# Performance work log

Hardware: AMD Instinct MI355X
Metric: run time of the kernel (lower is better)

## Reference

```python
import math
import numpy as np
import jax
import jax.numpy as jnp
from jax import lax

D_MODEL = 1024
BATCH = 2
SEQ = 8192
DEPTH = 2

CTX_LEN = 256
GRID_W = 64
N_EVEN = (DEPTH + 1) // 2
N_ODD = DEPTH // 2

SSD_HEADS = 16
SSD_HEAD_DIM = 64
SSD_WIDTH = SSD_HEADS * SSD_HEAD_DIM
SSD_GROUPS = 2
SSD_STATE = 128
SSD_CHUNK = 128
CONV_K = 5
CONV_CH = SSD_WIDTH + 2 * SSD_GROUPS * SSD_STATE

GLA_HEADS = 4
GLA_KEY_DIM = 128
GLA_VAL_DIM = 256
GLA_K = GLA_HEADS * GLA_KEY_DIM
GLA_V = GLA_HEADS * GLA_VAL_DIM
GLA_RANK = 16
GLA_GATE_NORMALIZER = 16.0
GLA_CHUNK = 64

E_SPLITS = (SSD_WIDTH, CONV_CH, 2 * SSD_HEADS, GLA_K, GLA_K, GLA_V, GLA_V, 2 * GLA_RANK)
E_IN = SSD_WIDTH + CONV_CH + 2 * SSD_HEADS + 2 * GLA_K + 2 * GLA_V + 2 * GLA_RANK
E_MIX = SSD_WIDTH + GLA_V

ATT_HEADS = 16
ATT_KV_HEADS = 4
ATT_GROUP = ATT_HEADS // ATT_KV_HEADS
ATT_HEAD_DIM = 128
ATT_W = ATT_HEADS * ATT_HEAD_DIM
ATT_KV_W = ATT_KV_HEADS * ATT_HEAD_DIM
WINDOW = 128
ATT_BLOCK = 128
ROPE_BASE = 10000.0
ROPE_FREQS = ATT_HEAD_DIM // 4
O_IN = 2 * ATT_KV_W + 2 * ATT_W
NORM_EPS = 1e-6


def rms_norm(t, g):
    tf = t.astype(jnp.float32)
    y = tf * lax.rsqrt(jnp.mean(tf * tf, axis=-1, keepdims=True) + NORM_EPS)
    return (y * g.astype(jnp.float32)).astype(t.dtype)


def split_cols(t, sizes):
    idx = np.cumsum(np.array(sizes))[:-1].tolist()
    return jnp.split(t, idx, axis=-1)


def _flip(t):
    return jnp.flip(t, axis=1)


def adaln(cvec, w, b):
    mod = (jnp.dot(jax.nn.silu(cvec), w) + b)[:, None, :]
    return jnp.split(mod, 3, axis=-1)


def centered_dwconv(t, w, b):
    half = (w.shape[0] - 1) // 2
    out = lax.conv_general_dilated(t, w.astype(t.dtype)[:, None, :], window_strides=(1,), padding=[(half, half)],
                                   dimension_numbers=('NWC', 'WIO', 'NWC'), feature_group_count=t.shape[-1])
    return out + b.astype(t.dtype)


def ssd_scan(xs, dt, a, bm, cm, init):
    bsz, seq, _, hd = xs.shape
    T = SSD_CHUNK
    nc = seq // T
    G, R, N = SSD_GROUPS, SSD_HEADS // SSD_GROUPS, SSD_STATE
    xdt = (xs * dt[..., None]).reshape(bsz, nc, T, G, R, hd)
    cs = jnp.cumsum((dt * a).reshape(bsz, nc, T, G, R), axis=2)
    bm = bm.reshape(bsz, nc, T, G, N)
    cm = cm.reshape(bsz, nc, T, G, N)
    incl = jnp.tril(jnp.ones((T, T), bool))[:, :, None, None]
    seg = jnp.exp(jnp.where(incl, cs[:, :, :, None] - cs[:, :, None, :], -jnp.inf))
    cb = jnp.einsum('bcign,bcjgn->bcijg', cm, bm)
    y_diag = jnp.einsum('bcijg,bcijgr,bcjgrp->bcigrp', cb, seg, xdt)
    u = jnp.einsum('bctgn,bctgr,bctgrp->bcgrpn', bm, jnp.exp(cs[:, :, -1:] - cs), xdt)
    chunk_decay = jnp.exp(cs[:, :, -1])

    def step(state, inp):
        d, uc = inp
        return d[..., None, None] * state + uc, state

    final, starts = lax.scan(step, init, (jnp.moveaxis(chunk_decay, 1, 0), jnp.moveaxis(u, 1, 0)))
    starts = jnp.moveaxis(starts, 0, 1)
    y_off = jnp.einsum('bcign,bcigr,bcgrpn->bcigrp', cm, jnp.exp(cs), starts)
    return (y_diag + y_off).reshape(bsz, seq, SSD_HEADS, hd), final


def ssd_mixer(z, xbc, dt_raw, conv_w, conv_b, dt_bias, a_log, d_skip, norm_g, init):
    bsz, seq, _ = z.shape
    xbc = jax.nn.silu(centered_dwconv(xbc, conv_w, conv_b))
    xs, bm, cm = split_cols(xbc, (SSD_WIDTH, SSD_GROUPS * SSD_STATE, SSD_GROUPS * SSD_STATE))
    xs = xs.reshape(bsz, seq, SSD_HEADS, SSD_HEAD_DIM)
    bm = bm.reshape(bsz, seq, SSD_GROUPS, SSD_STATE)
    cm = cm.reshape(bsz, seq, SSD_GROUPS, SSD_STATE)
    dt = jax.nn.softplus(dt_raw.reshape(bsz, seq, 2, SSD_HEADS) + dt_bias.astype(jnp.float32))
    a = -jnp.exp(a_log.astype(jnp.float32))
    y_f, fin_f = ssd_scan(xs, dt[:, :, 0], a[0], bm, cm, init[0])
    y_b, fin_b = ssd_scan(_flip(xs), _flip(dt[:, :, 1]), a[1], _flip(bm), _flip(cm), init[1])
    y = y_f + _flip(y_b) + d_skip.astype(jnp.float32)[:, None] * xs
    gsz = SSD_WIDTH // SSD_GROUPS
    y = y.reshape(bsz, seq, SSD_GROUPS, gsz) * jax.nn.silu(z).reshape(bsz, seq, SSD_GROUPS, gsz)
    y = rms_norm(y, norm_g.reshape(SSD_GROUPS, gsz))
    return y.reshape(bsz, seq, SSD_WIDTH), (fin_f, fin_b)


def gla_scan(q, k, v, lg, init):
    bsz, seq, nh, dk = q.shape
    dv = v.shape[-1]
    T = GLA_CHUNK
    nc = seq // T
    q = q.reshape(bsz, nc, T, nh, dk) * (dk ** -0.5)
    k = k.reshape(bsz, nc, T, nh, dk)
    v = v.reshape(bsz, nc, T, nh, dv)
    cs = jnp.cumsum(lg.reshape(bsz, nc, T, nh, dk), axis=2)
    q_dec = q * jnp.exp(cs)
    att = jnp.einsum('bcihd,bcjhd->bchij', q_dec, k * jnp.exp(-cs))
    att = jnp.where(jnp.tril(jnp.ones((T, T), bool)), att, 0.0)
    o_intra = jnp.einsum('bchij,bcjhe->bcihe', att, v)
    u = jnp.einsum('bcthd,bcthe->bchde', k * jnp.exp(cs[:, :, -1:] - cs), v)
    chunk_decay = jnp.exp(cs[:, :, -1])

    def step(state, inp):
        d, uc = inp
        return d[..., None] * state + uc, state

    final, starts = lax.scan(step, init, (jnp.moveaxis(chunk_decay, 1, 0), jnp.moveaxis(u, 1, 0)))
    starts = jnp.moveaxis(starts, 0, 1)
    o_inter = jnp.einsum('bcthd,bchde->bcthe', q_dec, starts)
    return (o_intra + o_inter).reshape(bsz, seq, nh, dv), final


def gla_mixer(q, k, v, g, g_lr, gate_w, gate_b, norm_g, init):
    bsz, seq, _ = q.shape
    lr = g_lr.reshape(bsz, seq, 2, GLA_RANK)
    logits = jnp.einsum('bldr,drk->bldk', lr, gate_w.astype(jnp.float32)) + gate_b.astype(jnp.float32)
    lg = (jax.nn.log_sigmoid(logits) / GLA_GATE_NORMALIZER).reshape(bsz, seq, 2, GLA_HEADS, GLA_KEY_DIM)
    qh = q.reshape(bsz, seq, GLA_HEADS, GLA_KEY_DIM)
    kh = k.reshape(bsz, seq, GLA_HEADS, GLA_KEY_DIM)
    vh = v.reshape(bsz, seq, GLA_HEADS, GLA_VAL_DIM)
    o_f, fin_f = gla_scan(qh, kh, vh, lg[:, :, 0], init[0])
    o_b, fin_b = gla_scan(_flip(qh), _flip(kh), _flip(vh), _flip(lg[:, :, 1]), init[1])
    o = rms_norm(o_f + _flip(o_b), norm_g.reshape(GLA_HEADS, GLA_VAL_DIM)).reshape(bsz, seq, GLA_V)
    return o * jax.nn.silu(g), (fin_f, fin_b)


def even_layer(x, xc, c, c_ctx, norm_g, mod_w, mod_b, w_in, conv_w, conv_b, dt_bias, a_log, d_skip,
               ssd_norm, gla_gate_w, gla_gate_b, gla_norm, w_out, update_ctx):
    f32 = jnp.float32

    def branch_inputs(stream, cvec):
        shift, scale, gate = adaln(cvec, mod_w, mod_b)
        h = rms_norm(stream, norm_g) * (1 + scale) + shift
        return [p.astype(f32) for p in split_cols(jnp.dot(h, w_in), E_SPLITS)], gate

    def mixers(parts, ssd_init, gla_init):
        z, xbc, dt_raw, q, k, v, g, g_lr = parts
        y_ssd, ssd_fin = ssd_mixer(z, xbc, dt_raw, conv_w, conv_b, dt_bias, a_log, d_skip, ssd_norm, ssd_init)
        y_gla, gla_fin = gla_mixer(q, k, v, g, g_lr, gla_gate_w, gla_gate_b, gla_norm, gla_init)
        return jnp.concatenate([y_ssd, y_gla], axis=-1), ssd_fin, gla_fin

    bsz = x.shape[0]
    ssd0 = jnp.zeros((bsz, SSD_GROUPS, SSD_HEADS // SSD_GROUPS, SSD_HEAD_DIM, SSD_STATE), f32)
    gla0 = jnp.zeros((bsz, GLA_HEADS, GLA_KEY_DIM, GLA_VAL_DIM), f32)
    ctx_parts, ctx_gate = branch_inputs(xc, c_ctx[None])
    y_c, ssd_fin, gla_fin = mixers(ctx_parts, (ssd0, ssd0), (gla0, gla0))
    lat_parts, lat_gate = branch_inputs(x, c)
    y, _, _ = mixers(lat_parts, ssd_fin, gla_fin)
    x = x + (lat_gate * jnp.dot(y, w_out)).astype(x.dtype)
    if update_ctx:
        xc = xc + (ctx_gate * jnp.dot(y_c, w_out)).astype(xc.dtype)
    return x, xc


def axial_rope_tables(seq):
    rows = seq // GRID_W
    row = jnp.repeat(jnp.arange(rows, dtype=jnp.float32), GRID_W)
    col = jnp.tile(jnp.arange(GRID_W, dtype=jnp.float32), rows)
    inv = 1.0 / (ROPE_BASE ** (jnp.arange(ROPE_FREQS, dtype=jnp.float32) / ROPE_FREQS))
    ang = jnp.stack([row[:, None] * inv, col[:, None] * inv], axis=1)
    return jnp.cos(ang), jnp.sin(ang)


def apply_axial_rope(t, cos, sin):
    bsz, seq, nh, dh = t.shape
    t = t.reshape(bsz, seq, nh, 2, 2, ROPE_FREQS)
    t1, t2 = t[..., 0, :], t[..., 1, :]
    cs = cos[None, :, None]
    sn = sin[None, :, None]
    return jnp.stack([t1 * cs - t2 * sn, t2 * cs + t1 * sn], axis=-2).reshape(bsz, seq, nh, dh)


def _heads(t, n):
    return t.reshape(t.shape[0], t.shape[1], n, ATT_HEAD_DIM)


def band_blocks(t, nb):
    tp = jnp.pad(t, ((0, 0), (ATT_BLOCK, ATT_BLOCK), (0, 0), (0, 0)))
    tp = tp.reshape(t.shape[0], nb + 2, ATT_BLOCK, t.shape[2], t.shape[3])
    return jnp.concatenate([tp[:, :-2], tp[:, 1:-1], tp[:, 2:]], axis=2)


def band_mask(nb, seq):
    qpos = jnp.arange(nb)[:, None] * ATT_BLOCK + jnp.arange(ATT_BLOCK)[None]
    kpos = (jnp.arange(nb)[:, None] - 1) * ATT_BLOCK + jnp.arange(3 * ATT_BLOCK)[None]
    inside = (kpos >= 0) & (kpos < seq)
    return (jnp.abs(qpos[:, :, None] - kpos[:, None, :]) <= WINDOW) & inside[:, None, :]


def attend_with_sink(qb, key_sets, sink):
    scores = []
    for k, _, mask in key_sets:
        spec = 'bnqhgd,bnkhd->bnhgqk' if k.ndim == 5 else 'bnqhgd,bkhd->bnhgqk'
        s = jnp.einsum(spec, qb, k)
        if mask is not None:
            s = jnp.where(mask[None, :, None, None], s, -jnp.inf)
        scores.append(s)
    sink_l = sink.reshape(ATT_KV_HEADS, ATT_GROUP)[None, None, :, :, None, None]
    m = sink_l
    for s in scores:
        m = jnp.maximum(m, jnp.max(s, axis=-1, keepdims=True))
    denom = jnp.exp(sink_l - m)[..., 0]
    out = 0.0
    for s, (_, v, _) in zip(scores, key_sets):
        p = jnp.exp(s - m)
        denom = denom + jnp.sum(p, axis=-1)
        spec = 'bnhgqk,bnkhd->bnqhgd' if v.ndim == 5 else 'bnhgqk,bkhd->bnqhgd'
        out = out + jnp.einsum(spec, p, v)
    return out / jnp.moveaxis(denom, -1, 2)[..., None]


def odd_layer(x, xc, c, c_ctx, norm_g, mod_w, mod_b, w_in, q_norm, k_norm, sink, w_out, update_ctx):
    f32 = jnp.float32
    bsz, seq, _ = x.shape
    n_ctx = xc.shape[1]
    scale = ATT_HEAD_DIM ** -0.5
# ... rest of the reference not shown
```

## Files before the change

kernel.hip:

```cpp
#include <hip/hip_runtime.h>
#include <hip/hip_cooperative_groups.h>
#include <stdint.h>
#include <math.h>
#include <cstdio>
namespace cg = cooperative_groups;
#ifndef PROBE_SKIP
#define PROBE_SKIP 0
#endif
#ifndef PROBE_MASK
#define PROBE_MASK 0u
#endif

typedef unsigned short bf16_t;
#define DEV __device__ __forceinline__

DEV float bf2f(bf16_t v) { return __uint_as_float(((unsigned)v) << 16); }
typedef float f32x2_t __attribute__((ext_vector_type(2))); typedef __bf16 bf16x2_t __attribute__((ext_vector_type(2)));
DEV unsigned pk2(float lo, float hi) { const f32x2_t v = {lo, hi}; const bf16x2_t b = __builtin_convertvector(v, bf16x2_t); return __builtin_bit_cast(unsigned, b); }
DEV bf16_t f2bf(float f) { return (bf16_t)(pk2(f, 0.f) & 0xffffu); }
DEV float fexp(float x) { return __builtin_amdgcn_exp2f(x * 1.4426950408889634f); }
DEV float siluf(float x) { return x / (1.f + fexp(-x)); }
DEV float silu_fast(float x) { return x * __builtin_amdgcn_rcpf(1.f + fexp(-x)); }
DEV float softplusf(float x) { return x > 20.f ? x : log1pf(fexp(x)); }
DEV float logsigmoidf(float x) { return fminf(x, 0.f) - log1pf(fexp(-fabsf(x))); }

constexpr int D = 1024, NB = 2, SEQ = 8192, CTXL = 256;
constexpr int ML = NB * SEQ;
constexpr int MC = NB * CTXL;
constexpr int MA = ML + MC;
constexpr int NCH = MA / 128;
constexpr int E_IN = 5696, O_IN = 5120, E_INP = 5888;
constexpr float EPS = 1e-6f;

constexpr size_t MiB = 1u << 20;
constexpr int CW_CSQ = 8192;
constexpr size_t WS_CTL = 0;
constexpr size_t WS_MOD = 1 * MiB;
constexpr size_t WS_ROPE = 1 * MiB + 128 * 1024;
constexpr size_t WS_SDEC = 1 * MiB + 256 * 1024;
constexpr size_t WS_GDEC = 1 * MiB + 384 * 1024;
constexpr size_t WS_W1T = 2 * MiB;
constexpr size_t WS_W2T = 14 * MiB;
constexpr size_t WS_W3T = 18 * MiB;
constexpr size_t WS_W4T = 28 * MiB;
constexpr size_t WS_Y0 = 32 * MiB;
constexpr size_t WS_Q0 = 98 * MiB;
constexpr size_t WS_K0 = WS_Q0 + 16 * MiB + 512 * 1024;
constexpr size_t WS_V0 = 131 * MiB;
constexpr size_t WS_DTLR = 164 * MiB;
constexpr size_t WS_XC1 = 168 * MiB + 512 * 1024;
constexpr size_t WS_XBC = 171 * MiB;
constexpr size_t WS_STATE = 171 * MiB;
constexpr size_t WS_TAIL = 237 * MiB;
constexpr size_t WS_H1 = 32 * MiB;
constexpr size_t WS_K1 = 65 * MiB;
constexpr size_t WS_V1 = 81 * MiB + 512 * 1024;
constexpr size_t WS_Q1 = 98 * MiB;
constexpr size_t WS_G1 = 171 * MiB;

DEV int row_vec(int row) { return row < ML ? (row / SEQ) : 2; }

namespace pg8 {
#define PG8_LAS __attribute__((address_space(3)))
typedef unsigned short bf16_t;
typedef short bf16x8 __attribute__((ext_vector_type(8)));
typedef float f32x4 __attribute__((ext_vector_type(4)));
typedef unsigned u32x4 __attribute__((ext_vector_type(4)));
constexpr int BM = 256, BK = 64, HALF = 128, HTB = HALF * BK * 2  , STAGE_BYTES = 8 * HTB, NXCD = 8, WGM = 8;

__host__ __device__ __forceinline__ int lds_byte(int r, int c) { const int st = (r >> 4) * 2 + (c >> 5), rr = r & 15, cc = c & 31, ob = rr * 64 + cc * 2; return st * 1024 + (ob ^ (((ob >> 9) & 1) << 5)); }
__host__ __device__ __forceinline__ void stage_rc(int b, int& R, int& C) { const int st = b / 1024, sb = b % 1024, swz = sb ^ (((sb >> 9) & 1) << 5); R = (st >> 1) * 16 + swz / 64; C = (st & 1) * 32 + (swz % 64) / 2; }
__host__ __device__ __forceinline__ int perm32(int rho) { const int n = rho >> 4, i = rho & 15; return 8 * (i >> 2) + 4 * n + (i & 3); }

struct Unit { int pm, pn; };
struct Gemm { const bf16_t* A; const bf16_t* Bt; int M, N, K; };

struct StaticOrder {
    int nM, nN, nwg, G, c;
    __host__ __device__ __forceinline__ void init(int M, int N, int G_, int c_) { nM = M / BM; nN = N / BM; nwg = nM * nN; G = G_; c = c_; }
    __host__ __device__ __forceinline__ bool next(int i, Unit& u) const {
        const long L = (long)i * G + c; if (L >= nwg) return false;
        int wgid = (int)L; { const int q = nwg / NXCD, r = nwg % NXCD, xcd = wgid % NXCD, off = wgid / NXCD; wgid = (xcd < r ? xcd * (q + 1) : r * (q + 1) + (xcd - r) * q) + off; }
        const int nig = WGM * nN, gid = wgid / nig, fm = gid * WGM, gsz = (nM - fm) < WGM ? (nM - fm) : WGM;
        u.pm = fm + ((wgid % nig) % gsz); u.pn = (wgid % nig) / gsz; return true;
    }
// ... 19 lines not shown
    static constexpr bool PERM = true, AFTER_DRAIN = false;
    bf16_t *Y0, *XBC, *Q0, *K0, *V0; float* DTLR;
    __device__ __forceinline__ void operator()(const f32x4 (&acc)[2][2][4][2], const Unit& u, int wr, int wc, int fr, int fq) const {
        const int pn = u.pn;
        if (pn == 22) {
            if (wc < 2) { const int row0 = u.pm * BM + wr * 64 + fr;
#pragma unroll
                for (int ai = 0; ai < 2; ++ai)
#pragma unroll
                    for (int m = 0; m < 4; ++m) { float* rp = DTLR + (size_t)(row0 + ai * HALF + m * 16) * 64 + wc * 32 + 8 * fq; *(f32x4*)rp = acc[ai][0][m][0]; *(f32x4*)(rp + 4) = acc[ai][0][m][1]; } }
            return;
        }
        bf16_t* base; int ld, colt; bool act = false;
        if (pn < 8) { base = Y0; ld = 2048; colt = pn * 256; act = true; }
        else if (pn < 14) { base = XBC; ld = 1536; colt = (pn - 8) * 256; }
        else if (pn < 16) { base = Q0; ld = 512; colt = (pn - 14) * 256; }
        else if (pn < 18) { base = K0; ld = 512; colt = (pn - 16) * 256; }
        else { base = V0; ld = 1024; colt = (pn - 18) * 256; }
        store_unit_bf16(acc, base, ld, colt, act, u, wr, wc, fr, fq);
    }
};
struct EpiProj1 {
    static constexpr bool PERM = true, AFTER_DRAIN = false;
    bf16_t *K1, *V1, *Q1, *G1; const float *qn, *kn, *rope; PG8_LAS float* part;
    __device__ __forceinline__ void operator()(const f32x4 (&acc)[2][2][4][2], const Unit& u, int wr, int wc, int fr, int fq) const {
        const int pn = u.pn; bf16_t* base; int ld, colt; bool act = false;
        if (pn < 2) { base = K1; ld = 512; colt = pn * 256; }
        else if (pn < 4) { base = V1; ld = 512; colt = (pn - 2) * 256; }
        else if (pn < 12) { base = Q1; ld = 2048; colt = (pn - 4) * 256; }
        else { base = G1; ld = 2048; colt = (pn - 12) * 256; act = true; }
        const bool isk = pn < 2, isq = pn >= 4 && pn < 12;
        if (!(isk || isq)) { store_unit_bf16(acc, base, ld, colt, act, u, wr, wc, fr, fq); return; }
#pragma unroll
        for (int ai = 0; ai < 2; ++ai)
#pragma unroll
            for (int m = 0; m < 4; ++m)
#pragma unroll
                for (int bj = 0; bj < 2; ++bj) { const f32x4 x0 = acc[ai][bj][m][0], x1 = acc[ai][bj][m][1];
                    float s = (x0[0] * x0[0] + x0[1] * x0[1]) + (x0[2] * x0[2] + x0[3] * x0[3]) + (x1[0] * x1[0] + x1[1] * x1[1]) + (x1[2] * x1[2] + x1[3] * x1[3]);
                    s += __shfl_xor(s, 16); s += __shfl_xor(s, 32);
                    if (fq == 0) part[(ai * HALF + wr * 64 + m * 16 + fr) * 8 + bj * 4 + wc] = s; }
        asm volatile("s_waitcnt lgkmcnt(0)" ::: "memory"); __builtin_amdgcn_s_barrier(); asm volatile("" ::: "memory");
        const int a = wc >> 1, f0 = 16 * (wc & 1) + 4 * fq;
        const float* gn = (isq ? qn : kn) + a * 64 + f0;
        const f32x4 g0 = *(const f32x4*)gn, g1 = *(const f32x4*)(gn + 32);
        const float osc = isq ? 0.08838834764831845f * 1.4426950408889634f : 1.f;
        const int col0 = colt + wc * 32 + 8 * fq;
        f32x4 w_[2][2][4][2];
#pragma unroll
// ... 23 lines not shown
                    for (int n = 0; n < 2; ++n) { w_[ai][bj][0][n] = w_[ai][bj][1][n]; w_[ai][bj][1][n] = w_[ai][bj][2][n]; w_[ai][bj][2][n] = w_[ai][bj][3][n]; }
        }
    }
};
struct EpiResid {
    static constexpr bool PERM = false, AFTER_DRAIN = false;
    const float* res; float* out; const float* mod; bool do_store;
    __device__ __forceinline__ void operator()(const f32x4 (&acc)[2][2][4][2], const Unit& u, int wr, int wc, int fr, int fq) const {
        const int b = (u.pm * BM) / 8192; const float* gate = mod + b * 3072 + 2048;
        const int col0 = u.pn * BM + wc * 32 + 4 * fq;
        f32x4 gv[2][2];
#pragma unroll
        for (int bj = 0; bj < 2; ++bj)
#pragma unroll
            for (int n = 0; n < 2; ++n) gv[bj][n] = *(const f32x4*)(gate + col0 + bj * HALF + n * 16);
#pragma unroll
        for (int ai = 0; ai < 2; ++ai)
#pragma unroll
            for (int m = 0; m < 4; ++m) { const size_t off = (size_t)(u.pm * BM + ai * HALF + wr * 64 + m * 16 + fr) * 1024 + col0;
#pragma unroll
                for (int bj = 0; bj < 2; ++bj)
#pragma unroll
                    for (int n = 0; n < 2; ++n) { const f32x4 r = *(const f32x4*)(res + off + bj * HALF + n * 16); const f32x4 ov_ = r + gv[bj][n] * acc[ai][bj][m][n]; if (do_store) *(f32x4*)(out + off + bj * HALF + n * 16) = ov_; } }
    }
};
template <class Epi, class Sched, bool ALIGN_EPI = false, bool SP2 = false, bool RS = false>
__device__ __forceinline__ void gemm_phase(PG8_LAS unsigned char* lds, const Gemm g, const Sched& S, const Epi& E, const PG8_LAS float* rs = nullptr) {
    const int tid = threadIdx.x, wid = __builtin_amdgcn_readfirstlane(tid >> 6), lane = tid & 63, wr = wid >> 2, wc = wid & 3, fr = lane & 15, fq = lane >> 4;
    const int K = g.K, nt = K / BK;
    unsigned voffA[2], voffB[2];
#pragma unroll
    for (int i = 0; i < 2; ++i) { int R, C; stage_rc(tid * 16 + i * 8192, R, C); const int Rb = Epi::PERM ? ((R & ~31) + perm32(R & 31)) : R;
        voffA[i] = (unsigned)(R * K + C) * 2u; voffB[i] = (unsigned)(Rb * K + C) * 2u; }
    const size_t kstep = (size_t)(BK * 2);
    const size_t hstep = (size_t)HALF * K * 2;
    const size_t tstep = 2 * hstep;
    const unsigned ldsw = (unsigned)wid * 1024u;
    const int aoff = lds_byte(wr * 64 + fr, fq * 8), boff = lds_byte(wc * 32 + fr, fq * 8);
#define PG8_SA(b, h) (((b) * 2 + (h)) * HTB)
#define PG8_SB(b, h) ((4 + (b) * 2 + (h)) * HTB)
#define PG8_STAGE(bufoff, gbase, voff) do { _Pragma("unroll") for (int _i = 0; _i < 2; ++_i) \
        __builtin_amdgcn_global_load_lds((const unsigned*)((const char*)(gbase) + (voff)[_i]), (PG8_LAS unsigned*)(lds + (bufoff) + ldsw + _i * 8192), 16, 0, 0); } while (0)
#define PG8_LDA(dst, b, h) do { _Pragma("unroll") for (int m = 0; m < 4; ++m) _Pragma("unroll") for (int k = 0; k < 2; ++k) dst[m][k] = *(const PG8_LAS bf16x8*)(lds + PG8_SA(b, h) + aoff + m * 2048 + k * 1024); } while (0)
#define PG8_LDB(dst, b, h) do { _Pragma("unroll") for (int n = 0; n < 2; ++n) _Pragma("unroll") for (int k = 0; k < 2; ++k) dst[n][k] = *(const PG8_LAS bf16x8*)(lds + PG8_SB(b, h) + boff + n * 2048 + k * 1024); } while (0)
#define PG8_MMA(ai, bj, At, Bt) do { __builtin_amdgcn_s_setprio(1); _Pragma("unroll") for (int m = 0; m < 4; ++m) _Pragma("unroll") for (int n = 0; n < 2; ++n) _Pragma("unroll") for (int k = 0; k < 2; ++k) \
        acc[ai][bj][m][n] = __builtin_amdgcn_mfma_f32_16x16x32_bf16(Bt[n][k], At[m][k], acc[ai][bj][m][n], 0, 0, 0); __builtin_amdgcn_s_setprio(0); } while (0)
// ... 113 lines not shown
constexpr int LDS_BYTES = 147456;
constexpr int MISC_OFF = 147456 - 128;

struct Params { const float* in[26]; float* out; unsigned char* ws; int ph_lo, ph_hi, rep, pad; };

DEV int virt_block() { const int G = (int)gridDim.x, b = (int)blockIdx.x; return (G % 8 == 0) ? (b % 8) * (G / 8) + b / 8 : b; }
DEV float wave_sum(float v) {
#pragma unroll
  for (int o = 1; o < 64; o <<= 1) v += __shfl_xor(v, o);
  return v;
}

DEV int w1_dest_row(int n) {
  if (n < 1024) return n;
  if (n < 2560) return 2048 + (n - 1024);
  if (n < 2592) return 5632 + (n - 2560);
  if (n < 3104) return 3584 + (n - 2592);
  if (n < 3616) return 4096 + (n - 3104);
  if (n < 4640) return 4608 + (n - 3616);
  if (n < 5664) return 1024 + (n - 4640);
  return n;
}
DEV int qk_pos(int d) { const int a = d >> 6, s = (d >> 5) & 1, f = d & 31; return 32 * (2 * a + (f >> 4)) + 8 * ((f >> 2) & 3) + 4 * s + (f & 3); }
DEV void transpose_item(const float* W, int K, int N, int k0, int n0, bf16_t* WT, int drow0, LAS float* scr, int lane, int headbase = -1, const float* kscale = nullptr) {
#pragma unroll 8
  for (int i = 0; i < 32; ++i) { const int kk = 2 * i + (lane >> 5); scr[kk * 33 + (lane & 31)] = W[(size_t)(k0 + kk) * N + n0 + (lane & 31)]; }
  LDS_WAIT(); asm volatile("" ::: "memory");
  const int c = lane & 7;
#pragma unroll
  for (int j = 0; j < 4; ++j) { const int n = (lane >> 3) + 8 * j; const LAS float* s = scr + (8 * c) * 33 + n;
    f32x4 k0s = {1.f, 1.f, 1.f, 1.f}, k1s = k0s; if (kscale) { k0s = *(const f32x4*)(kscale + k0 + 8 * c); k1s = *(const f32x4*)(kscale + k0 + 8 * c + 4); }
    v4u o; o.x = pk2(s[0 * 33] * k0s.x, s[1 * 33] * k0s.y); o.y = pk2(s[2 * 33] * k0s.z, s[3 * 33] * k0s.w); o.z = pk2(s[4 * 33] * k1s.x, s[5 * 33] * k1s.y); o.w = pk2(s[6 * 33] * k1s.z, s[7 * 33] * k1s.w);
    const int drow = headbase >= 0 ? headbase + qk_pos((n0 & 127) + n) : drow0 + n;
    *(v4u*)(WT + (size_t)drow * K + k0 + 8 * c) = o; }
  LDS_WAIT(); asm volatile("" ::: "memory");
}
DEV void prologue_phase(const Params& p, LAS unsigned char* lds) {
  const int tid = threadIdx.x, lane = tid & 63, wave = tid >> 6;
  unsigned char* ws = p.ws;
  float* MOD = (float*)(ws + WS_MOD);
  {
    LAS float* sc = (LAS float*)lds;
    LAS float* part = (LAS float*)(lds + 12288);
    for (int i = tid; i < 3072; i += 512) { const int v = i >> 10, k = i & 1023; const float cv = v < 2 ? p.in[1][v * 1024 + k] : p.in[3][k]; sc[i] = siluf(cv); }
    __syncthreads();
    for (int task = blockIdx.x; task < 192; task += gridDim.x) {
      const int l = task / 96, n0 = (task % 96) * 32; const float* w = l ? p.in[19] : p.in[5]; const float* bb = l ? p.in[20] : p.in[6];
      const int col = tid & 31, ks = tid >> 5;
      float a0 = 0.f, a1 = 0.f, a2 = 0.f;
#pragma unroll 16
// ... 8 lines not shown
    }
  }
  if (blockIdx.x == gridDim.x - 1) { float* rope = (float*)(ws + WS_ROPE);
    for (int idx = tid; idx < 4096; idx += 512) { const int pos = idx >> 5, f = idx & 31; const float inv = 1.0f / powf(10000.f, (float)f / 32.f); const float ang = (float)pos * inv; rope[idx] = cosf(ang); rope[4096 + idx] = sinf(ang); } }
  { v4u* z = (v4u*)(ws + WS_W1T + (size_t)E_IN * 1024 * 2); const v4u zero = {0u, 0u, 0u, 0u};
    for (int i = blockIdx.x * 512 + tid; i < (E_INP - E_IN) * 1024 * 2 / 16; i += gridDim.x * 512) z[i] = zero; }
  __syncthreads();
  {
    LAS float* scr = (LAS float*)(lds + wave * 16384);
    const int gw = blockIdx.x * NWAVES + wave, NGW = gridDim.x * NWAVES;
    constexpr int I1 = 16 * 178;
    for (int it = gw; it < I1; it += NGW) { const int kb = it / 178, nb = it % 178; transpose_item(p.in[7], 1024, E_IN, 64 * kb, 32 * nb, (bf16_t*)(ws + WS_W1T), w1_dest_row(32 * nb), scr, lane); }
  }
}
DEV void late_weights(const Params& p, LAS unsigned char* lds, int vblock, int nvblocks) {
  const int lane = threadIdx.x & 63, wave = threadIdx.x >> 6; unsigned char* ws = p.ws;
  LAS float* scr = (LAS float*)(lds + wave * 16384);
  constexpr int I2 = 32 * 32, I3 = 16 * 160, I4 = 32 * 32;
  for (int it = vblock * NWAVES + wave; it < I2 + I3 + I4; it += nvblocks * NWAVES) {
    int r = it;
    if (r < I2) { const int kb = r / 32, nb = r % 32; transpose_item(p.in[17], 2048, 1024, 64 * kb, 32 * nb, (bf16_t*)(ws + WS_W2T), 32 * nb, scr, lane, -1, kb < 16 ? p.in[13] : nullptr); continue; }
    r -= I2;
    if (r < I3) { const int kb = r / 160, nb = r % 160, n0 = 32 * nb; const bool qk = n0 < 512 || (n0 >= 1024 && n0 < 3072);
      transpose_item(p.in[21], 1024, O_IN, 64 * kb, n0, (bf16_t*)(ws + WS_W3T), n0, scr, lane, qk ? (n0 & ~127) : -1); continue; } r -= I3;
    { const int kb = r / 32, nb = r % 32; transpose_item(p.in[25], 2048, 1024, 64 * kb, 32 * nb, (bf16_t*)(ws + WS_W4T), 32 * nb, scr, lane); }
  }
}
DEV void prep_phase(const float* xlat, const float* xctx, const float* g, const float* mod, bf16_t* H) {
  const int lane = threadIdx.x & 63, wave = threadIdx.x >> 6, NW = gridDim.x * NWAVES;
  for (int row = blockIdx.x * NWAVES + wave; row < MA; row += 2 * NW) {
    const int row2 = row + NW; const bool has2 = row2 < MA;
    const float* s0 = row < ML ? xlat + (size_t)row * D : xctx + (size_t)(row - ML) * D;
    const float* s1 = has2 ? (row2 < ML ? xlat + (size_t)row2 * D : xctx + (size_t)(row2 - ML) * D) : s0;
    f32x4 v0[4], v1[4]; float ss0 = 0.f, ss1 = 0.f;
#pragma unroll
    for (int j = 0; j < 4; ++j) { v0[j] = *(const f32x4*)(s0 + 4 * lane + 256 * j); v1[j] = *(const f32x4*)(s1 + 4 * lane + 256 * j); }
#pragma unroll
    for (int j = 0; j < 4; ++j) { ss0 += (v0[j].x * v0[j].x + v0[j].y * v0[j].y) + (v0[j].z * v0[j].z + v0[j].w * v0[j].w); ss1 += (v1[j].x * v1[j].x + v1[j].y * v1[j].y) + (v1[j].z * v1[j].z + v1[j].w * v1[j].w); }
#pragma unroll
    for (int o = 1; o < 64; o <<= 1) { ss0 += __shfl_xor(ss0, o); ss1 += __shfl_xor(ss1, o); }
    const float r0 = rsqrtf(ss0 * (1.f / D) + EPS), r1 = rsqrtf(ss1 * (1.f / D) + EPS);
    const float* m0 = mod + row_vec(row) * 3072; const float* m1 = mod + row_vec(has2 ? row2 : row) * 3072;
#pragma unroll
    for (int j = 0; j < 4; ++j) { const int k = 4 * lane + 256 * j; const f32x4 gg = *(const f32x4*)(g + k);
      { const f32x4 sc = *(const f32x4*)(m0 + 1024 + k), sh = *(const f32x4*)(m0 + k); const f32x4 o = v0[j] * r0 * gg * (sc + 1.f) + sh;
        *(unsigned long long*)(H + (size_t)row * D + k) = (unsigned long long)pk2(o.x, o.y) | ((unsigned long long)pk2(o.z, o.w) << 32); }
      if (has2) { const f32x4 sc = *(const f32x4*)(m1 + 1024 + k), sh = *(const f32x4*)(m1 + k); const f32x4 o = v1[j] * r1 * gg * (sc + 1.f) + sh;
        *(unsigned long long*)(H + (size_t)row2 * D + k) = (unsigned long long)pk2(o.x, o.y) | ((unsigned long long)pk2(o.z, o.w) << 32); } }
  }
}
template <class F> DEV void small_gemm(const bf16_t* A, int lda, const bf16_t* Bt, int ldb, int K, int Mrows, int Ncols, F f) {
  const int lane = threadIdx.x & 63, wid = threadIdx.x >> 6, mt = wid >> 2, nt = wid & 3, r = lane & 15, q = lane >> 4;
  const int ntn = Ncols / 64, ntasks = (Mrows / 32) * ntn;
  for (int task = blockIdx.x; task < ntasks; task += gridDim.x) {
    const int row0 = (task / ntn) * 32 + mt * 16, col0 = (task % ntn) * 64 + nt * 16;
    const bf16_t* ap = A + (size_t)(row0 + r) * lda + 8 * q; const bf16_t* bp = Bt + (size_t)(col0 + r) * ldb + 8 * q;
    f32x4 acc = {0.f, 0.f, 0.f, 0.f};
#pragma unroll 8
    for (int k = 0; k < K; k += 32) { const bf16x8 a = *(const bf16x8*)(ap + k), b = *(const bf16x8*)(bp + k); acc = __builtin_amdgcn_mfma_f32_16x16x32_bf16(a, b, acc, 0, 0, 0); }
#pragma unroll
    for (int j = 0; j < 4; ++j) f(row0 + q * 4 + j, col0 + r, acc[j]);
  }
}

template <class F> DEV void small_gemm_splitk(const bf16_t* A, int lda, const bf16_t* Bt, int ldb, int K, int Mrows, int Ncols, LAS unsigned char* lds, const float* ssq  , F f) {
  const int tid = threadIdx.x, lane = tid & 63, wid = tid >> 6, r = lane & 15, q = lane >> 4;
  LAS float* red = (LAS float*)lds;
  const int ntn = Ncols / 64, ntasks = (Mrows / 32) * ntn, kw = K / 8;
  for (int task = virt_block(); task < ntasks; task += gridDim.x) {
    const int row0 = (task / ntn) * 32, col0 = (task % ntn) * 64;
    asm volatile("s_waitcnt vmcnt(0)" ::: "memory");
    const bf16_t* ap = A + (size_t)(row0 + r) * lda + wid * kw + 8 * q; const bf16_t* bp = Bt + (size_t)(col0 + r) * ldb + wid * kw + 8 * q;
    f32x4 acc[2][4];
#pragma unroll
    for (int mt = 0; mt < 2; ++mt)
#pragma unroll
      for (int nt = 0; nt < 4; ++nt) acc[mt][nt] = (f32x4){0.f, 0.f, 0.f, 0.f};
#pragma unroll 4
    for (int k = 0; k < kw; k += 32) {
      bf16x8 a[2], b[4];
#pragma unroll
      for (int mt = 0; mt < 2; ++mt) a[mt] = *(const bf16x8*)(ap + (size_t)(16 * mt) * lda + k);
#pragma unroll
      for (int nt = 0; nt < 4; ++nt) b[nt] = *(const bf16x8*)(bp + (size_t)(16 * nt) * ldb + k);
#pragma unroll
      for (int mt = 0; mt < 2; ++mt)
#pragma unroll
        for (int nt = 0; nt < 4; ++nt) acc[mt][nt] = __builtin_amdgcn_mfma_f32_16x16x32_bf16(a[mt], b[nt], acc[mt][nt], 0, 0, 0);
    }
    __syncthreads();
#pragma unroll
    for (int mt = 0; mt < 2; ++mt)
#pragma unroll
      for (int nt = 0; nt < 4; ++nt)
#pragma unroll
        for (int j = 0; j < 4; ++j) { const int rl = 16 * mt + 4 * q + j; float sc = 1.f;
          if (ssq && wid < 4) { const float* sp = ssq + ((size_t)(row0 + rl) * 2 + (wid >> 1)) * 2; sc = rsqrtf((sp[0] + sp[1]) * (1.f / 512.f) + EPS); }
          red[wid * 2048 + rl * 64 + 16 * nt + r] = acc[mt][nt][j] * sc; }
    __syncthreads();
#pragma unroll
    for (int o = 0; o < 4; ++o) { const int e = tid + 512 * o; float s = 0.f;
#pragma unroll
      for (int w = 0; w < 8; ++w) s += red[w * 2048 + e];
      f(row0 + (e >> 6), col0 + (e & 63), s, __shfl_xor(s, 1)); }
  }
}

DEV void qknorm_phase(bf16_t* Q1, bf16_t* K1, const float* qn, const float* kn, const float* rope, bool wr) {
  const int lane = threadIdx.x & 63, wave = threadIdx.x >> 6, hl = lane >> 4, d0 = (lane & 15) * 8;
  const float scale = 0.08838834764831845f * 1.4426950408889634f;
  float gq[8], gk[8];
#pragma unroll
  for (int e = 0; e < 8; ++e) { gq[e] = qn[d0 + e] * scale; gk[e] = kn[d0 + e]; }
  const int ax = d0 >> 6, sgn = (d0 >> 5) & 1, f0 = d0 & 31;
  for (int row = blockIdx.x * NWAVES + wave; row < MA; row += gridDim.x * NWAVES) {
    const bool lat = row < ML;
    v4u raw[5];
    raw[0] = *(const v4u*)(K1 + (size_t)row * 512 + hl * 128 + d0);
    if (lat) {
#pragma unroll
      for (int g = 0; g < 4; ++g) raw[1 + g] = *(const v4u*)(Q1 + (size_t)row * 2048 + (g * 4 + hl) * 128 + d0);
    }
    float cs[8], sn[8];
    if (lat) { const int t = row % SEQ, pos = ax ? (t & 63) : (t >> 6);
      const f32x4 c0 = *(const f32x4*)(rope + pos * 32 + f0), c1 = *(const f32x4*)(rope + pos * 32 + f0 + 4), s0 = *(const f32x4*)(rope + 4096 + pos * 32 + f0), s1 = *(const f32x4*)(rope + 4096 + pos * 32 + f0 + 4);
      cs[0] = c0.x; cs[1] = c0.y; cs[2] = c0.z; cs[3] = c0.w; cs[4] = c1.x; cs[5] = c1.y; cs[6] = c1.z; cs[7] = c1.w;
      sn[0] = s0.x; sn[1] = s0.y; sn[2] = s0.z; sn[3] = s0.w; sn[4] = s1.x; sn[5] = s1.y; sn[6] = s1.z; sn[7] = s1.w; }
// ... 701 lines not shown
  PH(1, prep_phase(p.in[0], p.in[2], p.in[4], MOD, H0))
  PH(2, {
    pg8::Gemm g{H0, (const bf16_t*)(ws + WS_W1T), MA, E_INP, D}; pg8::StaticOrder S; S.init(MA, E_INP, gridDim.x, (int)blockIdx.x);
    pg8::EpiProj0 E{(bf16_t*)(ws + WS_Y0), (bf16_t*)(ws + WS_XBC), (bf16_t*)(ws + WS_Q0), (bf16_t*)(ws + WS_K0), (bf16_t*)(ws + WS_V0), (float*)(ws + WS_DTLR)};
    pg8::gemm_phase<pg8::EpiProj0, pg8::StaticOrder, true, true>(lds, g, S, E); })
  PH(3, ssd_prep_phase((const bf16_t*)(ws + WS_XBC), p.in[8], p.in[9], (bf16_t*)p.out, (const float*)(ws + WS_DTLR), p.in[10], p.in[11], (float*)((char*)p.out + DO_SDT), (float*)((char*)p.out + DO_SCS), (float*)(ws + WS_SDEC)))
  PH(4, { ssd_u_phase((const bf16_t*)p.out, (const float*)((char*)p.out + DO_SDT), (const float*)((char*)p.out + DO_SCS), (bf16_t*)(ws + WS_STATE), lds);
    { const int nbusy = (NCH * 4) % (int)gridDim.x, nfree = (int)gridDim.x - nbusy;
      const int vb_ = virt_block(); if (vb_ >= nbusy || nfree <= 0) { __syncthreads(); late_weights(p, lds, nfree > 0 ? vb_ - nbusy : vb_, nfree > 0 ? nfree : (int)gridDim.x); } } })
  PH(5, ssd_scan_phase((bf16_t*)(ws + WS_STATE), (const float*)(ws + WS_SDEC), wr))
  PH(6, { ssd_y_phase((const bf16_t*)p.out, (const float*)((char*)p.out + DO_SDT), (const float*)((char*)p.out + DO_SCS), (const bf16_t*)(ws + WS_STATE), p.in[12], (bf16_t*)(ws + WS_Y0), (float*)(ws + WS_SSQ), lds, wr);
    if (wr) gla_cs_phase((const float*)(ws + WS_DTLR), p.in[14], p.in[15], (h16_t*)ws, (h16_t*)p.out, (float*)(ws + WS_GDEC), lds, (unsigned*)(ws + WS_CTL) + CW_CSQ); })
  PH(8, gla_u_phase((const bf16_t*)(ws + WS_K0), (const bf16_t*)(ws + WS_V0), (const h16_t*)ws, (const h16_t*)p.out, (bf16_t*)(ws + WS_STATE), lds))
  PH(9, gla_scan_phase((bf16_t*)(ws + WS_STATE), (const float*)(ws + WS_GDEC), wr))
  PH(10, gla_o_phase((const bf16_t*)(ws + WS_Q0), (const bf16_t*)(ws + WS_K0), (const bf16_t*)(ws + WS_V0), (const h16_t*)ws, (const h16_t*)p.out, (const bf16_t*)(ws + WS_STATE), p.in[16], (bf16_t*)(ws + WS_Y0), lds, wr))
  PH(11, {
    pg8::Gemm g{(const bf16_t*)(ws + WS_Y0), (const bf16_t*)(ws + WS_W2T), ML, D, 2048}; pg8::StaticOrder S; S.init(ML, D, gridDim.x, (int)blockIdx.x);
    const float* SSQ = (const float*)(ws + WS_SSQ);
    LAS float* rs = (LAS float*)(lds + 131072);
    { pg8::Unit u0; if (S.next(0, u0) && threadIdx.x < 256) { const size_t row = (size_t)u0.pm * 256 + threadIdx.x;
        const float r0 = rsqrtf((SSQ[(row * 2 + 0) * 2] + SSQ[(row * 2 + 0) * 2 + 1]) * (1.f / 512.f) + EPS), r1 = rsqrtf((SSQ[(row * 2 + 1) * 2] + SSQ[(row * 2 + 1) * 2 + 1]) * (1.f / 512.f) + EPS);
        rs[threadIdx.x * 2] = r0 / r1; rs[threadIdx.x * 2 + 1] = r1; } }
    __syncthreads();
    pg8::EpiResid E{p.in[0], X1, MOD, true};
    pg8::gemm_phase<pg8::EpiResid, pg8::StaticOrder, true, true, true>(lds, g, S, E, rs);
    const float* ctx = p.in[2]; float* XC1 = (float*)(ws + WS_XC1); const float* gate = MOD + 2 * 3072 + 2048;
    small_gemm_splitk((const bf16_t*)(ws + WS_Y0) + (size_t)ML * 2048, 2048, (const bf16_t*)(ws + WS_W2T), 2048, 2048, MC, D, lds, SSQ + (size_t)ML * 4,
               [=](int m, int n, float v, float) { XC1[(size_t)m * D + n] = ctx[(size_t)m * D + n] + gate[n] * v; }); })
  PH(12, prep_phase(X1, (const float*)(ws + WS_XC1), p.in[18], MOD + 3 * 3072, (bf16_t*)(ws + WS_H1)))
  PH(13, {
    pg8::Gemm g{(const bf16_t*)(ws + WS_H1), (const bf16_t*)(ws + WS_W3T), ML, O_IN, D}; pg8::StaticOrder S; S.init(ML, O_IN, gridDim.x, (int)blockIdx.x);
    pg8::EpiProj1 E{(bf16_t*)(ws + WS_K1), (bf16_t*)(ws + WS_V1), (bf16_t*)(ws + WS_Q1), (bf16_t*)(ws + WS_G1), p.in[22], p.in[23], (const float*)(ws + WS_ROPE), (LAS float*)(lds + 131072)};
    pg8::gemm_phase<pg8::EpiProj1, pg8::StaticOrder, true, true>(lds, g, S, E);
    bf16_t* K1 = (bf16_t*)(ws + WS_K1); bf16_t* V1 = (bf16_t*)(ws + WS_V1);
    small_gemm_splitk((const bf16_t*)(ws + WS_H1) + (size_t)ML * D, D, (const bf16_t*)(ws + WS_W3T), D, D, MC, 1024, lds, nullptr,
               [=](int m, int n, float v, float vn) { if (n & 1) return; const unsigned w = pk2(v, vn);
                 if (n < 512) *(unsigned*)(K1 + (size_t)(ML + m) * 512 + n) = w; else *(unsigned*)(V1 + (size_t)(ML + m) * 512 + (n - 512)) = w; }); })
  PH(15, attn_phase((bf16_t*)(ws + WS_Q1), (const bf16_t*)(ws + WS_K1), (const bf16_t*)(ws + WS_V1), (const bf16_t*)(ws + WS_G1), p.in[24], p.in[22], p.in[23], lds, wr))
  PH(16, {
    pg8::Gemm g{(const bf16_t*)(ws + WS_Q1), (const bf16_t*)(ws + WS_W4T), ML, D, 2048}; pg8::StaticOrder S; S.init(ML, D, gridDim.x, (int)blockIdx.x);
    pg8::EpiResid E{X1, p.out, MOD + 3 * 3072, wr};
    pg8::gemm_phase<pg8::EpiResid, pg8::StaticOrder, true, true>(lds, g, S, E); })
#undef PH
#undef IN
#undef SEAM
}
extern "C" void kernel_launch(void* const* d_in, const int* in_sizes, int n_in, void* d_out, int out_size, void* d_ws, size_t ws_size, hipStream_t stream) {
  static int grid_blocks = 0;
  if (!grid_blocks) {
    int dev = 0, cus = 0, per_cu = 0;
    hipGetDevice(&dev);
    hipDeviceGetAttribute(&cus, hipDeviceAttributeMultiprocessorCount, dev);
    hipFuncSetAttribute((const void*)mega, hipFuncAttributeMaxDynamicSharedMemorySize, LDS_BYTES);
    hipOccupancyMaxActiveBlocksPerMultiprocessor(&per_cu, (const void*)mega, NWAVES * 64, LDS_BYTES);
    if (per_cu < 1) { fprintf(stderr, "kernel_launch: occupancy query says %d blocks per CU\n", per_cu); per_cu = 1; }
    if (per_cu > 1) per_cu = 1;
    grid_blocks = cus * per_cu;
  }
  hipMemsetAsync((char*)d_ws + WS_CTL, 0, 64 * 1024, stream);
  Params base{};
  for (int i = 0; i < 26; ++i) base.in[i] = (const float*)d_in[i];
  base.out = (float*)d_out; base.ws = (unsigned char*)d_ws;
  auto launch = [&](int lo, int hi) {
    Params p = base; p.ph_lo = lo; p.ph_hi = hi; p.rep = (int)PROBE_MASK; void* args[] = {&p};
    hipError_t e = hipLaunchCooperativeKernel((const void*)mega, dim3(grid_blocks), dim3(NWAVES * 64), args, LDS_BYTES, stream);
    if (e != hipSuccess) fprintf(stderr, "cooperative launch failed: %s (grid %d)\n", hipGetErrorString(e), grid_blocks);
  };
  launch(0, 17);
}
```

Baseline: 1.134 ms.

## Fuse odd-layer prep norm into residual GEMM epilogue and proj bias

Removes the separate prep phase (phase 12) by having the residual GEMM epilogue write the pre-normalization modulated bf16 input H1 directly and atomically accumulate per-row sum of squares. The RMS normalization is deferred to the projection GEMM epilogue as a per-row scale plus a precomputed column bias (shift times weight), which is computed during weight transposition. This saves a full read and write of the activations plus a grid barrier, at the cost of atomics, extra epilogue arithmetic, a bias precomputation, and rounding the unnormalized activations to bf16. Workspace buffers are relocated to avoid aliasing, and the zeroed control region is enlarged.

```diff
diff --git a/kernel.hip b/kernel.hip
--- a/kernel.hip
+++ b/kernel.hip
@@ -35,6 +35,8 @@
 constexpr size_t MiB = 1u << 20;
 constexpr int CW_CSQ = 8192;
 constexpr size_t WS_CTL = 0;
+constexpr size_t WS_SSQ1 = 64 * 1024;
+constexpr size_t WS_CB = 160 * 1024;
 constexpr size_t WS_MOD = 1 * MiB;
 constexpr size_t WS_ROPE = 1 * MiB + 128 * 1024;
 constexpr size_t WS_SDEC = 1 * MiB + 256 * 1024;
@@ -52,15 +54,16 @@
 constexpr size_t WS_XBC = 171 * MiB;
 constexpr size_t WS_STATE = 171 * MiB;
 constexpr size_t WS_TAIL = 237 * MiB;
-constexpr size_t WS_H1 = 32 * MiB;
-constexpr size_t WS_K1 = 65 * MiB;
-constexpr size_t WS_V1 = 81 * MiB + 512 * 1024;
-constexpr size_t WS_Q1 = 98 * MiB;
+constexpr size_t WS_H1 = 98 * MiB;
+constexpr size_t WS_K1 = 131 * MiB;
+constexpr size_t WS_V1 = 147 * MiB + 512 * 1024;
+constexpr size_t WS_Q1 = 32 * MiB;
 constexpr size_t WS_G1 = 171 * MiB;
 
 DEV int row_vec(int row) { return row < ML ? (row / SEQ) : 2; }
 
 namespace pg8 {
+constexpr int O_IN_ = 5120;
 #define PG8_LAS __attribute__((address_space(3)))
 typedef unsigned short bf16_t;
 typedef short bf16x8 __attribute__((ext_vector_type(8)));
@@ -126,9 +129,23 @@
 };
 struct EpiProj1 {
     static constexpr bool PERM = true, AFTER_DRAIN = false;
-    bf16_t *K1, *V1, *Q1, *G1; const float *qn, *kn, *rope; PG8_LAS float* part;
-    __device__ __forceinline__ void operator()(const f32x4 (&acc)[2][2][4][2], const Unit& u, int wr, int wc, int fr, int fq) const {
+    bf16_t *K1, *V1, *Q1, *G1; const float *qn, *kn, *rope; PG8_LAS float* part; const float *ssq1, *cb;
+    __device__ __forceinline__ void operator()(const f32x4 (&acc_)[2][2][4][2], const Unit& u, int wr, int wc, int fr, int fq) const {
         const int pn = u.pn; bf16_t* base; int ld, colt; bool act = false;
+        f32x4 acc[2][2][4][2];
+        { const float* cbp = cb + ((u.pm * BM) / 8192) * O_IN_ + pn * BM + wc * 32 + 8 * fq; f32x4 cbv[2][2];
+#pragma unroll
+          for (int bj = 0; bj < 2; ++bj)
+#pragma unroll
+              for (int n = 0; n < 2; ++n) cbv[bj][n] = *(const f32x4*)(cbp + bj * HALF + 4 * n);
+#pragma unroll
+          for (int ai = 0; ai < 2; ++ai)
+#pragma unroll
+              for (int m = 0; m < 4; ++m) { const float rs_ = __builtin_amdgcn_rsqf(ssq1[u.pm * BM + ai * HALF + wr * 64 + m * 16 + fr] * (1.f / 1024.f) + 1e-6f);
+#pragma unroll
+                  for (int bj = 0; bj < 2; ++bj)
+#pragma unroll
+                      for (int n = 0; n < 2; ++n) acc[ai][bj][m][n] = acc_[ai][bj][m][n] * rs_ + cbv[bj][n]; } }
         if (pn < 2) { base = K1; ld = 512; colt = pn * 256; }
         else if (pn < 4) { base = V1; ld = 512; colt = (pn - 2) * 256; }
         else if (pn < 12) { base = Q1; ld = 2048; colt = (pn - 4) * 256; }
@@ -198,6 +215,32 @@
                 for (int bj = 0; bj < 2; ++bj)
 #pragma unroll
                     for (int n = 0; n < 2; ++n) { const f32x4 r = *(const f32x4*)(res + off + bj * HALF + n * 16); const f32x4 ov_ = r + gv[bj][n] * acc[ai][bj][m][n]; if (do_store) *(f32x4*)(out + off + bj * HALF + n * 16) = ov_; } }
+    }
+};
+struct EpiResidH {
+    static constexpr bool PERM = true, AFTER_DRAIN = false;
+    const float* res; float* out; const float* mod0; const float* g1; const float* mod1; bf16_t* H; float* ssq1;
+    __device__ __forceinline__ void operator()(const f32x4 (&acc)[2][2][4][2], const Unit& u, int wr, int wc, int fr, int fq) const {
+        const int b = (u.pm * BM) / 8192; const float* gate = mod0 + b * 3072 + 2048; const float* sc1 = mod1 + b * 3072 + 1024;
+        const int col0 = u.pn * BM + wc * 32 + 8 * fq;
+        f32x4 gv[2][2], gs[2][2];
+#pragma unroll
+        for (int bj = 0; bj < 2; ++bj)
+#pragma unroll
+            for (int n = 0; n < 2; ++n) { const int c = col0 + bj * HALF + 4 * n; gv[bj][n] = *(const f32x4*)(gate + c); gs[bj][n] = *(const f32x4*)(g1 + c) * (*(const f32x4*)(sc1 + c) + 1.f); }
+#pragma unroll
+        for (int ai = 0; ai < 2; ++ai)
+#pragma unroll
+            for (int m = 0; m < 4; ++m) { const int row = u.pm * BM + ai * HALF + wr * 64 + m * 16 + fr; const size_t off = (size_t)row * 1024 + col0; float ss = 0.f;
+#pragma unroll
+                for (int bj = 0; bj < 2; ++bj) { const f32x4 x0 = *(const f32x4*)(res + off + bj * HALF) + gv[bj][0] * acc[ai][bj][m][0], x1 = *(const f32x4*)(res + off + bj * HALF + 4) + gv[bj][1] * acc[ai][bj][m][1];
+                    *(f32x4*)(out + off + bj * HALF) = x0; *(f32x4*)(out + off + bj * HALF + 4) = x1;
+                    ss += (x0[0] * x0[0] + x0[1] * x0[1]) + (x0[2] * x0[2] + x0[3] * x0[3]) + (x1[0] * x1[0] + x1[1] * x1[1]) + (x1[2] * x1[2] + x1[3] * x1[3]);
+                    const f32x4 h0 = x0 * gs[bj][0], h1 = x1 * gs[bj][1];
+                    u32x4 w; w.x = cvt_pk_bf16(h0[0], h0[1]); w.y = cvt_pk_bf16(h0[2], h0[3]); w.z = cvt_pk_bf16(h1[0], h1[1]); w.w = cvt_pk_bf16(h1[2], h1[3]);
+                    *(u32x4*)(H + off + bj * HALF) = w; }
+                ss += __shfl_xor(ss, 16); ss += __shfl_xor(ss, 32);
+                if (fq == 0) atomicAdd(ssq1 + row, ss); }
     }
 };
 template <class Epi, class Sched, bool ALIGN_EPI = false, bool SP2 = false, bool RS = false>
@@ -357,10 +400,16 @@
   return n;
 }
 DEV int qk_pos(int d) { const int a = d >> 6, s = (d >> 5) & 1, f = d & 31; return 32 * (2 * a + (f >> 4)) + 8 * ((f >> 2) & 3) + 4 * s + (f & 3); }
-DEV void transpose_item(const float* W, int K, int N, int k0, int n0, bf16_t* WT, int drow0, LAS float* scr, int lane, int headbase = -1, const float* kscale = nullptr) {
+DEV void transpose_item(const float* W, int K, int N, int k0, int n0, bf16_t* WT, int drow0, LAS float* scr, int lane, int headbase = -1, const float* kscale = nullptr, const float* shv = nullptr, float* cb = nullptr) {
 #pragma unroll 8
   for (int i = 0; i < 32; ++i) { const int kk = 2 * i + (lane >> 5); scr[kk * 33 + (lane & 31)] = W[(size_t)(k0 + kk) * N + n0 + (lane & 31)]; }
   LDS_WAIT(); asm volatile("" ::: "memory");
+  if (cb) {
+    const int nn = lane & 31, hf = lane >> 5; float s0 = 0.f, s1 = 0.f, s2 = 0.f;
+#pragma unroll 8
+    for (int i = 0; i < 32; ++i) { const float w = scr[(hf * 32 + i) * 33 + nn]; const int k = k0 + hf * 32 + i; s0 += shv[k] * w; s1 += shv[3072 + k] * w; s2 += shv[6144 + k] * w; }
+    s0 += __shfl_xor(s0, 32); s1 += __shfl_xor(s1, 32); s2 += __shfl_xor(s2, 32);
+    if (hf == 0) { const int drow = headbase >= 0 ? headbase + qk_pos((n0 & 127) + nn) : drow0 + nn; atomicAdd(cb + drow, s0); atomicAdd(cb + N + drow, s1); atomicAdd(cb + 2 * N + drow, s2); } }
   const int c = lane & 7;
 #pragma unroll
   for (int j = 0; j < 4; ++j) { const int n = (lane >> 3) + 8 * j; const LAS float* s = scr + (8 * c) * 33 + n;
@@ -415,7 +464,7 @@
     if (r < I2) { const int kb = r / 32, nb = r % 32; transpose_item(p.in[17], 2048, 1024, 64 * kb, 32 * nb, (bf16_t*)(ws + WS_W2T), 32 * nb, scr, lane, -1, kb < 16 ? p.in[13] : nullptr); continue; }
     r -= I2;
     if (r < I3) { const int kb = r / 160, nb = r % 160, n0 = 32 * nb; const bool qk = n0 < 512 || (n0 >= 1024 && n0 < 3072);
-      transpose_item(p.in[21], 1024, O_IN, 64 * kb, n0, (bf16_t*)(ws + WS_W3T), n0, scr, lane, qk ? (n0 & ~127) : -1); continue; } r -= I3;
+      transpose_item(p.in[21], 1024, O_IN, 64 * kb, n0, (bf16_t*)(ws + WS_W3T), n0, scr, lane, qk ? (n0 & ~127) : -1, nullptr, (const float*)(ws + WS_MOD) + 3 * 3072, (float*)(ws + WS_CB)); continue; } r -= I3;
     { const int kb = r / 32, nb = r % 32; transpose_item(p.in[25], 2048, 1024, 64 * kb, 32 * nb, (bf16_t*)(ws + WS_W4T), 32 * nb, scr, lane); }
   }
 }
@@ -456,7 +505,7 @@
   }
 }
 
-template <class F> DEV void small_gemm_splitk(const bf16_t* A, int lda, const bf16_t* Bt, int ldb, int K, int Mrows, int Ncols, LAS unsigned char* lds, const float* ssq  , F f) {
+template <class F> DEV void small_gemm_splitk(const bf16_t* A, int lda, const bf16_t* Bt, int ldb, int K, int Mrows, int Ncols, LAS unsigned char* lds, float* rowsum  , const float* ssq  , F f) {
   const int tid = threadIdx.x, lane = tid & 63, wid = tid >> 6, r = lane & 15, q = lane >> 4;
   LAS float* red = (LAS float*)lds;
   const int ntn = Ncols / 64, ntasks = (Mrows / 32) * ntn, kw = K / 8;
@@ -495,7 +544,8 @@
     for (int o = 0; o < 4; ++o) { const int e = tid + 512 * o; float s = 0.f;
 #pragma unroll
       for (int w = 0; w < 8; ++w) s += red[w * 2048 + e];
-      f(row0 + (e >> 6), col0 + (e & 63), s, __shfl_xor(s, 1)); }
+      float rv = f(row0 + (e >> 6), col0 + (e & 63), s, __shfl_xor(s, 1));
+      if (rowsum) { rv = wave_sum(rv); if (lane == 0) atomicAdd(rowsum + row0 + (e >> 6), rv); } }
   }
 }
 
@@ -1243,20 +1293,22 @@
         const float r0 = rsqrtf((SSQ[(row * 2 + 0) * 2] + SSQ[(row * 2 + 0) * 2 + 1]) * (1.f / 512.f) + EPS), r1 = rsqrtf((SSQ[(row * 2 + 1) * 2] + SSQ[(row * 2 + 1) * 2 + 1]) * (1.f / 512.f) + EPS);
         rs[threadIdx.x * 2] = r0 / r1; rs[threadIdx.x * 2 + 1] = r1; } }
     __syncthreads();
-    pg8::EpiResid E{p.in[0], X1, MOD, true};
-    pg8::gemm_phase<pg8::EpiResid, pg8::StaticOrder, true, true, true>(lds, g, S, E, rs);
-    const float* ctx = p.in[2]; float* XC1 = (float*)(ws + WS_XC1); const float* gate = MOD + 2 * 3072 + 2048;
-    small_gemm_splitk((const bf16_t*)(ws + WS_Y0) + (size_t)ML * 2048, 2048, (const bf16_t*)(ws + WS_W2T), 2048, 2048, MC, D, lds, SSQ + (size_t)ML * 4,
-               [=](int m, int n, float v, float) { XC1[(size_t)m * D + n] = ctx[(size_t)m * D + n] + gate[n] * v; }); })
-  PH(12, prep_phase(X1, (const float*)(ws + WS_XC1), p.in[18], MOD + 3 * 3072, (bf16_t*)(ws + WS_H1)))
+    float* SSQ1 = (float*)(ws + WS_SSQ1); bf16_t* H1 = (bf16_t*)(ws + WS_H1); const float* g1 = p.in[18]; const float* MOD1 = MOD + 3 * 3072;
+    pg8::EpiResidH E{p.in[0], X1, MOD, g1, MOD1, H1, SSQ1};
+    pg8::gemm_phase<pg8::EpiResidH, pg8::StaticOrder, true, true, true>(lds, g, S, E, rs);
+    const float* ctx = p.in[2]; const float* gate = MOD + 2 * 3072 + 2048; const float* sc1c = MOD1 + 2 * 3072 + 1024;
+    small_gemm_splitk((const bf16_t*)(ws + WS_Y0) + (size_t)ML * 2048, 2048, (const bf16_t*)(ws + WS_W2T), 2048, 2048, MC, D, lds, SSQ1 + ML, SSQ + (size_t)ML * 4,
+               [=](int m, int n, float v, float vn) { const float x1 = ctx[(size_t)m * D + n] + gate[n] * v, x1n = ctx[(size_t)m * D + (n ^ 1)] + gate[n ^ 1] * vn;
+                 if (!(n & 1)) *(unsigned*)(H1 + (size_t)(ML + m) * D + n) = pk2(x1 * g1[n] * (1.f + sc1c[n]), x1n * g1[n + 1] * (1.f + sc1c[n + 1])); return x1 * x1; }); })
   PH(13, {
     pg8::Gemm g{(const bf16_t*)(ws + WS_H1), (const bf16_t*)(ws + WS_W3T), ML, O_IN, D}; pg8::StaticOrder S; S.init(ML, O_IN, gridDim.x, (int)blockIdx.x);
-    pg8::EpiProj1 E{(bf16_t*)(ws + WS_K1), (bf16_t*)(ws + WS_V1), (bf16_t*)(ws + WS_Q1), (bf16_t*)(ws + WS_G1), p.in[22], p.in[23], (const float*)(ws + WS_ROPE), (LAS float*)(lds + 131072)};
+    pg8::EpiProj1 E{(bf16_t*)(ws + WS_K1), (bf16_t*)(ws + WS_V1), (bf16_t*)(ws + WS_Q1), (bf16_t*)(ws + WS_G1), p.in[22], p.in[23], (const float*)(ws + WS_ROPE), (LAS float*)(lds + 131072), (const float*)(ws + WS_SSQ1), (const float*)(ws + WS_CB)};
     pg8::gemm_phase<pg8::EpiProj1, pg8::StaticOrder, true, true>(lds, g, S, E);
     bf16_t* K1 = (bf16_t*)(ws + WS_K1); bf16_t* V1 = (bf16_t*)(ws + WS_V1);
-    small_gemm_splitk((const bf16_t*)(ws + WS_H1) + (size_t)ML * D, D, (const bf16_t*)(ws + WS_W3T), D, D, MC, 1024, lds, nullptr,
-               [=](int m, int n, float v, float vn) { if (n & 1) return; const unsigned w = pk2(v, vn);
-                 if (n < 512) *(unsigned*)(K1 + (size_t)(ML + m) * 512 + n) = w; else *(unsigned*)(V1 + (size_t)(ML + m) * 512 + (n - 512)) = w; }); })
+    small_gemm_splitk((const bf16_t*)(ws + WS_H1) + (size_t)ML * D, D, (const bf16_t*)(ws + WS_W3T), D, D, MC, 1024, lds, nullptr, nullptr,
+               [=](int m, int n, float v, float vn) { if (n & 1) return 0.f; const float* CB = (const float*)(ws + WS_CB) + 2 * O_IN; const float rs1 = rsqrtf(((const float*)(ws + WS_SSQ1))[ML + m] * (1.f / 1024.f) + EPS);
+                 const unsigned w = pk2(v * rs1 + CB[n], vn * rs1 + CB[n + 1]);
+                 if (n < 512) *(unsigned*)(K1 + (size_t)(ML + m) * 512 + n) = w; else *(unsigned*)(V1 + (size_t)(ML + m) * 512 + (n - 512)) = w; return 0.f; }); })
   PH(15, attn_phase((bf16_t*)(ws + WS_Q1), (const bf16_t*)(ws + WS_K1), (const bf16_t*)(ws + WS_V1), (const bf16_t*)(ws + WS_G1), p.in[24], p.in[22], p.in[23], lds, wr))
   PH(16, {
     pg8::Gemm g{(const bf16_t*)(ws + WS_Q1), (const bf16_t*)(ws + WS_W4T), ML, D, 2048}; pg8::StaticOrder S; S.init(ML, D, gridDim.x, (int)blockIdx.x);
@@ -1278,7 +1330,7 @@
     if (per_cu > 1) per_cu = 1;
     grid_blocks = cus * per_cu;
   }
-  hipMemsetAsync((char*)d_ws + WS_CTL, 0, 64 * 1024, stream);
+  hipMemsetAsync((char*)d_ws + WS_CTL, 0, 256 * 1024, stream);
   Params base{};
   for (int i = 0; i < 26; ++i) base.in[i] = (const float*)d_in[i];
   base.out = (float*)d_out; base.ws = (unsigned char*)d_ws;
```

Measured after the change: 1.130 ms. About the same (-0.4%).
